# Performance work log

Hardware: AMD Instinct MI355X
Metric: run time of the kernel (lower is better)

Reference implementation:

```python
import jax, jax.numpy as jnp
from jax import lax
import numpy as np

D_MODEL = 1024
BATCH = 1
SEQ = 16384
DEPTH = 2
DEC_BATCH = 32
DEC_SEQ = 8
PAST_LEN = 16384

D_CONV = 3 * D_MODEL // 8
CONV_WIDTH = 31
CONV_STATE = CONV_WIDTH - 1
HEAD_DIM = 64
DIL_GROUPS = ((128, 1), (512, 4), (2048, 16))
HEADS_PER_GROUP = 4
N_HEADS = HEADS_PER_GROUP * len(DIL_GROUPS)
D_ATTN = N_HEADS * HEAD_DIM
Q_BLOCK = 128
N_BUCKETS = 32
MAX_DISTANCE = 2048
D_SGU = 3 * D_MODEL // 8
SGU_GROUPS = 4
CHUNK = 128
D_POOL = 3 * D_MODEL // 8
POOL_WINDOWS = (2, 4, 8, 16)
POOL_STATE = max(POOL_WINDOWS) - 1
D_FF = ((8 * D_MODEL // 3 + 255) // 256) * 256
D_PLE = 256
N_BRANCH = 4
SPLITS = (2 * D_CONV,
          2 * D_CONV + D_ATTN,
          2 * D_CONV + 2 * D_ATTN,
          2 * D_CONV + 3 * D_ATTN,
          2 * D_CONV + 3 * D_ATTN + 2 * D_SGU,
          2 * D_CONV + 3 * D_ATTN + 2 * D_SGU + D_POOL)
D_IN = SPLITS[-1] + N_BRANCH * D_MODEL
EPS = 1e-6
NEG_INF = -1e30


def _rmsnorm(x, g):
    xf = x.astype(jnp.float32)
    y = xf * lax.rsqrt(jnp.mean(xf * xf, axis=-1, keepdims=True) + EPS)
    return (y * g.astype(jnp.float32)).astype(x.dtype)


def _layernorm(x, g, b):
    xf = x.astype(jnp.float32)
    mu = jnp.mean(xf, axis=-1, keepdims=True)
    xc = xf - mu
    y = xc * lax.rsqrt(jnp.mean(xc * xc, axis=-1, keepdims=True) + 1e-5)
    return (y * g.astype(jnp.float32) + b.astype(jnp.float32)).astype(x.dtype)


def _t5_bucket(dist):
    max_exact = N_BUCKETS // 2
    d = np.asarray(dist)
    large = max_exact + (np.log(np.maximum(d, 1) / max_exact)
                         / np.log(MAX_DISTANCE / max_exact)
                         * (N_BUCKETS - max_exact)).astype(np.int64)
    large = np.minimum(large, N_BUCKETS - 1)
    return np.where(d < max_exact, d, large).astype(np.int32)


def _dilated_attention(q, k, v, qidx, offsets, bias):
    B, T, H, hd = q.shape
    qb = Q_BLOCK if T % Q_BLOCK == 0 else T
    nb = T // qb
    offs = jnp.asarray(offsets, jnp.int32)
    bias_t = bias.T.astype(jnp.float32)
    scale = HEAD_DIM ** -0.5

    def block(args):
        qblk, qi = args
        idx = qi[:, None] - offs[None, :]
        valid = idx >= 0
        idx = jnp.maximum(idx, 0)
        kg = jnp.take(k, idx, axis=1)
        vg = jnp.take(v, idx, axis=1)
        s = jnp.einsum("bqhd,bqkhd->bqhk", qblk, kg).astype(jnp.float32) * scale + bias_t
        s = jnp.where(valid[None, :, None, :], s, NEG_INF)
        m = jnp.max(s, axis=-1, keepdims=True)
        p = jnp.exp(s - m)
        den = jnp.sum(p, axis=-1, keepdims=True)
        o = jnp.einsum("bqhk,bqkhd->bqhd", p, vg.astype(jnp.float32)) / den
        return o, (m + jnp.log(den))[..., 0]

    qs = q.reshape(B, nb, qb, H, hd).swapaxes(0, 1)
    qis = qidx.reshape(nb, qb)
    o, lse = lax.map(block, (qs, qis))
    return o.swapaxes(0, 1).reshape(B, T, H, hd), lse.swapaxes(0, 1).reshape(B, T, H)


def _layer(x, pe, prev_conv, prev_pool, prev_kv, pos0, lp, rel_bias):
    B, T, _ = x.shape
    dt = x.dtype
    h = _rmsnorm(x, lp["norm_mix"])
    z = h @ lp["w_in"]
    za, zq, zk, zv, zc, zd, zg = jnp.split(z, SPLITS, axis=-1)

    a, b = jnp.split(za, 2, axis=-1)
    glu = a * jax.nn.sigmoid(b)
    ext = jnp.concatenate([prev_conv.astype(dt), glu], axis=1)
    cv = lax.conv_general_dilated(ext, lp["conv_w"][:, None, :].astype(dt), (1,), "VALID",
                                  dimension_numbers=("NWC", "WIO", "NWC"),
                                  feature_group_count=D_CONV) + lp["conv_b"]
    cv = jax.nn.silu(_layernorm(cv, lp["conv_ln_g"], lp["conv_ln_b"]))
    br_a = cv @ lp["w_a_out"]
    new_conv = ext[:, ext.shape[1] - CONV_STATE:]

    q = _rmsnorm(zq.reshape(B, T, N_HEADS, HEAD_DIM), lp["q_norm"])
    k = _rmsnorm(zk.reshape(B, T, N_HEADS, HEAD_DIM), lp["k_norm"])
    v = zv.reshape(B, T, N_HEADS, HEAD_DIM)
    outs, lses, new_kv = [], [], []
    for gi, (win, dil) in enumerate(DIL_GROUPS):
        hs = slice(gi * HEADS_PER_GROUP, (gi + 1) * HEADS_PER_GROUP)
        kv_new = jnp.stack([k[:, :, hs], v[:, :, hs]], axis=2)
        L = prev_kv[gi].shape[1]
        kv_ext = jnp.concatenate([prev_kv[gi].astype(dt), kv_new], axis=1)
        offsets = dil * np.arange(win // dil + 1)
        bias = rel_bias[_t5_bucket(offsets)][:, hs]
        qidx = L + jnp.arange(T, dtype=jnp.int32)
        o, lse = _dilated_attention(q[:, :, hs], kv_ext[:, :, 0], kv_ext[:, :, 1], qidx, offsets, bias)
        outs.append(o)
        lses.append(lse)
        keep = L if L > 0 else min(win, T)
        new_kv.append(kv_ext[:, kv_ext.shape[1] - keep:])
    alpha = jax.nn.softmax(jnp.stack(lses, axis=0), axis=0)
    o = jnp.sum(alpha[..., None] * jnp.stack(outs, axis=0), axis=0)
    br_b = o.reshape(B, T, HEADS_PER_GROUP * HEAD_DIM).astype(dt) @ lp["w_b_out"]

    u, vv = jnp.split(zc, 2, axis=-1)
    vv = _layernorm(vv, lp["sgu_ln_g"], lp["sgu_ln_b"])
    cl = min(T, CHUNK)
    nc = T // cl
    tril = np.tril(np.ones((cl, cl), dtype=bool))
    ws = jnp.where(tril[None], lp["sgu_w"][:, :cl, :cl], 0)
    vr = vv.reshape(B, nc, cl, SGU_GROUPS, D_SGU // SGU_GROUPS)
    sv = jnp.einsum("gij,bcjgd->bcigd", ws, vr) + lp["sgu_b"][:, :cl].T[None, None, :, :, None]
    br_c = (u * sv.reshape(B, T, D_SGU)) @ lp["w_c_out"]

    P = POOL_STATE
    ext_d = jnp.concatenate([prev_pool.astype(dt), zd], axis=1)
    xf = ext_d.astype(jnp.float32)
    S = jnp.concatenate([jnp.zeros((B, 1, D_POOL), jnp.float32), jnp.cumsum(xf, axis=1)], axis=1)
    pos = pos0 + jnp.arange(T)
    cur = xf[:, P:]
    gw = D_POOL // len(POOL_WINDOWS)
    parts = []
    for j, w in enumerate(POOL_WINDOWS):
        cs = slice(j * gw, (j + 1) * gw)
        win_sum = S[:, P + 1:P + 1 + T, cs] - S[:, P + 1 - w:P + 1 - w + T, cs]
        cnt = jnp.minimum(w, pos + 1).astype(jnp.float32)
        parts.append(win_sum / cnt[None, :, None] - cur[:, :, cs])
    pooled = jnp.stack(parts, axis=2).astype(dt)
    mixed = jnp.einsum("btgc,gcd->btgd", pooled, lp["pool_w"]).reshape(B, T, D_POOL) * lp["pool_scale"]
    br_d = mixed @ lp["w_d_out"]
    new_pool = ext_d[:, ext_d.shape[1] - P:]

    gates = jax.nn.sigmoid(zg.reshape(B, T, N_BRANCH, D_MODEL))
    merged = (gates[:, :, 0] * br_a + gates[:, :, 1] * br_b
              + gates[:, :, 2] * br_c + gates[:, :, 3] * br_d)
    x = x + merged @ lp["w_o"]
    h2 = _rmsnorm(x, lp["norm_ffn"])
    x = x + (jax.nn.silu(h2 @ lp["w_gate"]) * (h2 @ lp["w_up"])) @ lp["w_down"]
    x = x + (pe @ lp["w_ple"]) * jax.nn.sigmoid(_rmsnorm(x, lp["ple_norm"]) @ lp["w_ple_gate"])
    return x, new_kv, new_conv, new_pool, vv


def setup_inputs(seed: int = 0) -> dict:
    key = jax.random.key(seed)
    ks = iter(jax.random.split(key, 64))

    def nrm(shape, scale=1.0):
        return scale * jax.random.normal(next(ks), shape, jnp.float32)

    def gain(shape):
        return 1.0 + 0.05 * nrm(shape)

    lens = [min(w, PAST_LEN) for w, _ in DIL_GROUPS]
    return {
        "x_prompt": nrm((BATCH, SEQ, D_MODEL)),
        "x_sample": nrm((DEC_BATCH, DEC_SEQ, D_MODEL)),
        "cache_kv_w128": nrm((DEPTH, DEC_BATCH, lens[0], 2, HEADS_PER_GROUP, HEAD_DIM)),
        "cache_kv_w512": nrm((DEPTH, DEC_BATCH, lens[1], 2, HEADS_PER_GROUP, HEAD_DIM)),
        "cache_kv_w2048": nrm((DEPTH, DEC_BATCH, lens[2], 2, HEADS_PER_GROUP, HEAD_DIM)),
        "state_conv": nrm((DEPTH, DEC_BATCH, CONV_STATE, D_CONV), 0.5),
        "state_pool": nrm((DEPTH, DEC_BATCH, POOL_STATE, D_POOL)),
        "p_prompt": nrm((DEPTH, BATCH, SEQ, D_PLE)),
        "p_sample": nrm((DEPTH, DEC_BATCH, DEC_SEQ, D_PLE)),
        "rel_bias": nrm((N_BUCKETS, N_HEADS), 0.2),
        "norm_mix": gain((DEPTH, D_MODEL)),
        "w_in": nrm((DEPTH, D_MODEL, D_IN), D_MODEL ** -0.5),
        "conv_w": nrm((DEPTH, CONV_WIDTH, D_CONV), CONV_WIDTH ** -0.5),
        "conv_b": nrm((DEPTH, D_CONV), 0.02),
        "conv_ln_g": gain((DEPTH, D_CONV)),
        "conv_ln_b": nrm((DEPTH, D_CONV), 0.02),
        "w_a_out": nrm((DEPTH, D_CONV, D_MODEL), D_CONV ** -0.5),
        "q_norm": gain((DEPTH, HEAD_DIM)),
        "k_norm": gain((DEPTH, HEAD_DIM)),
        "w_b_out": nrm((DEPTH, HEADS_PER_GROUP * HEAD_DIM, D_MODEL), (HEADS_PER_GROUP * HEAD_DIM) ** -0.5),
        "sgu_ln_g": gain((DEPTH, D_SGU)),
        "sgu_ln_b": nrm((DEPTH, D_SGU), 0.02),
        "sgu_w": nrm((DEPTH, SGU_GROUPS, CHUNK, CHUNK), CHUNK ** -0.5),
        "sgu_b": 1.0 + 0.1 * nrm((DEPTH, SGU_GROUPS, CHUNK)),
        "w_c_out": nrm((DEPTH, D_SGU, D_MODEL), D_SGU ** -0.5),
        "pool_w": nrm((DEPTH, len(POOL_WINDOWS), D_POOL // len(POOL_WINDOWS), D_POOL // len(POOL_WINDOWS)),
                      (D_POOL // len(POOL_WINDOWS)) ** -0.5),
        "pool_scale": 1.0 + 0.1 * nrm((DEPTH, D_POOL)),
        "w_d_out": nrm((DEPTH, D_POOL, D_MODEL), D_POOL ** -0.5),
        "w_o": nrm((DEPTH, D_MODEL, D_MODEL), D_MODEL ** -0.5),
        "norm_ffn": gain((DEPTH, D_MODEL)),
        "w_gate": nrm((DEPTH, D_MODEL, D_FF), D_MODEL ** -0.5),
        "w_up": nrm((DEPTH, D_MODEL, D_FF), D_MODEL ** -0.5),
        "w_down": nrm((DEPTH, D_FF, D_MODEL), D_FF ** -0.5),
        "ple_norm": gain((DEPTH, D_MODEL)),
        "w_ple_gate": nrm((DEPTH, D_MODEL, D_MODEL), D_MODEL ** -0.5),
        "w_ple": nrm((DEPTH, D_PLE, D_MODEL), D_PLE ** -0.5),
    }
# ... rest of the reference not shown
```

## Files before the change

### kernel.hip

```cpp
#include <hip/hip_runtime.h>
#include <hip/hip_cooperative_groups.h>
#include <cstdio>
#include <cstdint>
namespace cg = cooperative_groups;

#ifndef MK_ONE_LAUNCH
#define MK_ONE_LAUNCH 1
#endif

#ifndef REP_P0
#define REP_P0 1
#endif
#ifndef DRY_SUB
#define DRY_SUB -1
#endif
#ifndef P0R_T
#define P0R_T 1
#define P0R_X 1
#define P0R_C 1
#endif
#ifndef REP_Z
#define REP_Z 1
#endif
#ifndef REP_POSTZ
// ... 107 lines not shown
        int wgid = (int)L; { const int q = nwg / NXCD, r = nwg % NXCD, xcd = wgid % NXCD, off = wgid / NXCD; wgid = (xcd < r ? xcd * (q + 1) : r * (q + 1) + (xcd - r) * q) + off; }
        const int nig = wgm * nN, gid = wgid / nig, fm = gid * wgm, gsz = (nM - fm) < wgm ? (nM - fm) : wgm;
        u.pm = fm + ((wgid % nig) % gsz); u.pn = (wgid % nig) / gsz; return true;
    }
    __device__ __forceinline__ void a_ready(const Unit&) const {}
    __device__ __forceinline__ void done(const Unit&) const {}
};


enum EpiMode { EP_Z = 0, EP_BR_FIRST = 1, EP_BR_MID = 2, EP_BR_LAST = 3, EP_RES = 4, EP_GLU = 5, EP_PL = 6, EP_PLE = 7, EP_BRC = 8 };
struct UnitX;
__device__ __forceinline__ void unpackg8(const u32x2 w, float (&g)[8]) {
#pragma unroll
    for (int j = 0; j < 4; ++j) { g[j] = (float)((w.x >> (8 * j)) & 0xffu) + 0.5f; g[4 + j] = (float)((w.y >> (8 * j)) & 0xffu) + 0.5f; }
}
struct Epi {
    static constexpr bool PERM = true, AFTER_DRAIN = false;
    int mode;
    const float* rowss;
    bf16_t* ob; int ldb;
    float* of;
    const float* rin_p; const float* rin_s;
    const bf16_t* rin_b;
    float* rs_out;
    unsigned char* gate8;
    const bf16_t* pl;
    float* mg;
    __device__ __forceinline__ bool needs_rstd() const { return mode == EP_Z || mode == EP_PLE || mode == EP_GLU; }
    __device__ __forceinline__ float row_rstd(int row) const { return rsqrtf(rowss[row] * (1.0f / 1024.0f) + EPS); }
    __device__ __forceinline__ const float* res_base(int row) const { return (row < MP) ? rin_p : (rin_s - (size_t)MP * 1024); }
    __device__ __forceinline__ float epi8(int row, int col, f32x4 v0, f32x4 v1, float r, const float* rbase) const {
        float ss = 0.f;
        if (mode == EP_Z) {
            v0 *= r; v1 *= r;
            if (col < ZG) {
                u32x4 w; w.x = cvt_pk_bf16(v0[0], v0[1]); w.y = cvt_pk_bf16(v0[2], v0[3]); w.z = cvt_pk_bf16(v1[0], v1[1]); w.w = cvt_pk_bf16(v1[2], v1[3]);
                *(u32x4*)(ob + (size_t)row * ldb + col) = w;
            } else if (col < DIN) {
                unsigned q[8];
#pragma unroll
                for (int j = 0; j < 4; ++j) { q[j] = (unsigned)(sigmoidf_(v0[j]) * 256.0f); q[4 + j] = (unsigned)(sigmoidf_(v1[j]) * 256.0f); }
#pragma unroll
                for (int j = 0; j < 8; ++j) q[j] = q[j] > 255u ? 255u : q[j];
                u32x2 w; w.x = q[0] | (q[1] << 8) | (q[2] << 16) | (q[3] << 24); w.y = q[4] | (q[5] << 8) | (q[6] << 16) | (q[7] << 24);
                *(u32x2*)(gate8 + (size_t)row * 4096 + (col - ZG)) = w;
            }
        } else if (mode == EP_BR_FIRST || mode == EP_BR_MID || mode == EP_BR_LAST) {
            float g[8]; unpackg8(*(const u32x2*)(gate8 + (size_t)row * 4096 + col), g);
#pragma unroll
            for (int j = 0; j < 8; ++j) g[j] *= (1.0f / 256.0f);
            v0[0] *= g[0]; v0[1] *= g[1]; v0[2] *= g[2]; v0[3] *= g[3];
            v1[0] *= g[4]; v1[1] *= g[5]; v1[2] *= g[6]; v1[3] *= g[7];
            float* mp = mg + (size_t)row * 1024 + col;
            if (mode != EP_BR_FIRST) { v0 += *(const f32x4*)mp; v1 += *(const f32x4*)(mp + 4); }
            if (mode != EP_BR_LAST) { *(f32x4*)mp = v0; *(f32x4*)(mp + 4) = v1; }
            else {
                u32x4 w; w.x = cvt_pk_bf16(v0[0], v0[1]); w.y = cvt_pk_bf16(v0[2], v0[3]); w.z = cvt_pk_bf16(v1[0], v1[1]); w.w = cvt_pk_bf16(v1[2], v1[3]);
                *(u32x4*)(ob + (size_t)row * ldb + col) = w;
            }
        } else if (mode == EP_RES || mode == EP_PLE) {
            f32x4 x0, x1;
            if (rin_b) { float xr[8]; unpack8(*(const u32x4*)(rin_b + (size_t)row * 1024 + col), xr); x0 = (f32x4){xr[0], xr[1], xr[2], xr[3]}; x1 = (f32x4){xr[4], xr[5], xr[6], xr[7]}; }
            else { const float* rp = rbase + (size_t)row * 1024 + col; x0 = *(const f32x4*)rp; x1 = *(const f32x4*)(rp + 4); }
            if (mode == EP_PLE) {
                float p[8]; unpack8(*(const u32x4*)(pl + (size_t)row * 1024 + col), p);
                v0[0] = p[0] * sigmoidf_(v0[0] * r); v0[1] = p[1] * sigmoidf_(v0[1] * r); v0[2] = p[2] * sigmoidf_(v0[2] * r); v0[3] = p[3] * sigmoidf_(v0[3] * r);
                v1[0] = p[4] * sigmoidf_(v1[0] * r); v1[1] = p[5] * sigmoidf_(v1[1] * r); v1[2] = p[6] * sigmoidf_(v1[2] * r); v1[3] = p[7] * sigmoidf_(v1[3] * r);
            }
            x0 += v0; x1 += v1;
            if (of) { float* op = of + (size_t)row * 1024 + col; *(f32x4*)op = x0; *(f32x4*)(op + 4) = x1; }
            if (ob) {
                u32x4 w; w.x = cvt_pk_bf16(x0[0], x0[1]); w.y = cvt_pk_bf16(x0[2], x0[3]); w.z = cvt_pk_bf16(x1[0], x1[1]); w.w = cvt_pk_bf16(x1[2], x1[3]);
                *(u32x4*)(ob + (size_t)row * ldb + col) = w;
            }
            ss = (x0[0] * x0[0] + x0[1] * x0[1]) + (x0[2] * x0[2] + x0[3] * x0[3]) + (x1[0] * x1[0] + x1[1] * x1[1]) + (x1[2] * x1[2] + x1[3] * x1[3]);
        } else {
            u32x4 w; w.x = cvt_pk_bf16(v0[0], v0[1]); w.y = cvt_pk_bf16(v0[2], v0[3]); w.z = cvt_pk_bf16(v1[0], v1[1]); w.w = cvt_pk_bf16(v1[2], v1[3]);
            *(u32x4*)(ob + (size_t)row * ldb + col) = w;
        }
        return ss;
// ... 86 lines not shown
            }
            if (ssq) { ss += __shfl_xor(ss, 16); ss += __shfl_xor(ss, 32); if (fq == 0) unsafeAtomicAdd(rs_out + row, ss); }
            if (i < 7) {
#pragma unroll
                for (int bj = 0; bj < 2; ++bj) { cb[bj] = nb[bj]; cp[bj] = np[bj]; cf[bj][0] = nf[bj][0]; cf[bj][1] = nf[bj][1]; }
            }
            asm volatile("" ::: "memory");
        }
#undef RES_LOAD
    }
    template <class U>
    __device__ __forceinline__ void operator()(const f32x4 (&acc)[2][2][4][2], const U& u, int wr, int wc, int fr, int fq) const {
        const int rowb = u.pm * BM + wr * 64 + fr;
        const int colb = u.pn * BM + wc * 32 + 8 * fq;
        if (mode == EP_BRC) { brc_store(acc, u.seg, rowb, colb); return; }
        float rs8[8];
        if (needs_rstd()) {
#pragma unroll
            for (int i = 0; i < 8; ++i) rs8[i] = rowss[rowb + (i >> 2) * HALF + (i & 3) * 16];
            __builtin_amdgcn_sched_barrier(0);
#pragma unroll
            for (int i = 0; i < 8; ++i) rs8[i] = rsqrtf(rs8[i] * (1.0f / 1024.0f) + EPS);
        } else {
#pragma unroll
            for (int i = 0; i < 8; ++i) rs8[i] = 1.0f;
        }
        if (mode == EP_GLU) {
            const int colh = u.pn * HALF + wc * 32 + 8 * fq;
#pragma unroll
            for (int ai = 0; ai < 2; ++ai)
// ... 105 lines not shown
#undef PG8_VOFF
#undef PG8_LDA
#undef PG8_LDB
#undef PG8_MMA
#undef PG8_WAIT_V
#undef PG8_WAIT_L
#undef PG8_BAR
#undef PG8_SCHED
#undef PG8_SETUNIT
}

struct SegSched {
    StaticOrder so; int nseg;
    int split_rounds;
    const bf16_t* A0; const bf16_t* B0; int K0;
    const unsigned char* ws; const unsigned char* wl;
    __device__ __forceinline__ bool next(int i, UnitX& u) const {
        const int q = (nseg == 1) ? i : (i >> 2), sg = (nseg == 1) ? 0 : (i & 3);
        Unit b;
        if (split_rounds > 0) {
            const int c = so.c; long L;
            if (c < 128) L = (q < split_rounds) ? (long)c + 128 * q : (long)128 * split_rounds + c + 256 * (q - split_rounds);
            else L = (long)128 * split_rounds + c + 256 * q;
            if (!so.next_at(L, b)) return false;
        } else if (!so.next(q, b)) return false;
        u.pm = b.pm; u.pn = b.pn; u.seg = sg; u.zero_after = (sg == nseg - 1);
        if (nseg == 1) { u.A = A0; u.Bt = B0; u.K = K0; }
        else {
            const size_t ao = sg == 0 ? WS_ACTA : (sg == 1 ? WS_ACTB : (sg == 2 ? WS_ACTC : WS_ACTD));
            const size_t bo = sg == 0 ? W_A : (sg == 1 ? W_B : (sg == 2 ? W_C : W_D));
            u.A = (const bf16_t*)(ws + ao); u.Bt = (const bf16_t*)(wl + bo); u.K = (sg == 1) ? 256 : 384;
        }
        return true;
    }
};
}


__device__ const unsigned char T5_BUCKET[3][132] = {
 {0,1,2,3,4,5,6,7,8,9,10,11,12,13,14,15,16,16,16,16,16,16,17,17,17,17,17,17,17,17,18,18,18,18,18,18,18,18,18,18,19,19,19,19,19,19,19,19,19,19,19,19,19,19,20,20,20,20,20,20,20,20,20,20,20,20,20,20,20,20,20,20,20,21,21,21,21,21,21,21,21,21,21,21,21,21,21,21,21,21,21,21,21,21,21,21,21,21,21,22,22,22,22,22,22,22,22,22,22,22,22,22,22,22,22,22,22,22,22,22,22,22,22,22,22,22,22,22,22,0,0,0},
 {0,4,8,12,16,16,17,17,18,18,19,19,19,19,20,20,20,20,20,21,21,21,21,21,21,22,22,22,22,22,22,22,22,22,23,23,23,23,23,23,23,23,23,23,23,23,24,24,24,24,24,24,24,24,24,24,24,24,24,24,24,24,25,25,25,25,25,25,25,25,25,25,25,25,25,25,25,25,25,25,25,25,25,26,26,26,26,26,26,26,26,26,26,26,26,26,26,26,26,26,26,26,26,26,26,26,26,26,26,26,26,26,26,27,27,27,27,27,27,27,27,27,27,27,27,27,27,27,27,0,0,0},
 {0,16,18,19,20,21,21,22,22,23,23,23,24,24,24,24,25,25,25,25,25,26,26,26,26,26,26,26,26,27,27,27,27,27,27,27,27,27,27,28,28,28,28,28,28,28,28,28,28,28,28,28,29,29,29,29,29,29,29,29,29,29,29,29,29,29,29,29,29,29,30,30,30,30,30,30,30,30,30,30,30,30,30,30,30,30,30,30,30,30,30,30,30,30,30,31,31,31,31,31,31,31,31,31,31,31,31,31,31,31,31,31,31,31,31,31,31,31,31,31,31,31,31,31,31,31,31,31,31,0,0,0}};
// ... 538 lines not shown
            for (int i = CT + 14; i >= 2; --i) lv[i] += lv[i - 2];
#pragma unroll
            for (int q = 0; q < CT; ++q) res[q] = wg >= 1 ? lv[15 + q] : res[q];
#pragma unroll
            for (int i = CT + 14; i >= 4; --i) lv[i] += lv[i - 4];
#pragma unroll
            for (int q = 0; q < CT; ++q) res[q] = wg >= 2 ? lv[15 + q] : res[q];
#pragma unroll
            for (int i = CT + 14; i >= 8; --i) lv[i] += lv[i - 8];
#pragma unroll
            for (int q = 0; q < CT; ++q) res[q] = wg >= 3 ? lv[15 + q] : res[q];
            const int wlen = 2 << wg;
            bf16_t* op = (bf16_t*)(ws + WS_ACTD) + (size_t)(mbase + t0) * 384 + c;
#pragma unroll
            for (int q = 0; q < CT; ++q) {
                const int cnt = (s < 0) ? min(wlen, t0 + q + 1) : wlen;
                const float pv = res[q] / (float)cnt - x[15 + q];
                if (q < nt) op[(size_t)q * 384] = (bf16_t)(cvt_pk_bf16(pv, 0.f) & 0xffffu);
            }
        }
    }
    float lg[6], lb[6];
    { const float* gp = a->in[IN_CLNG] + l * 384 + lane; const float* bp = a->in[IN_CLNB] + l * 384 + lane;
#pragma unroll
      for (int i = 0; i < 6; ++i) { lg[i] = gp[64 * i]; lb[i] = bp[64 * i]; } }
    __syncthreads();
    for (int tt = wave; tt < nt; tt += 8) {
        float x[6]; float sm = 0.f;
#pragma unroll
        for (int i = 0; i < 6; ++i) { x[i] = CV[tt * 384 + lane + 64 * i]; sm += x[i]; }
        const float mean = wave_sum(sm) * (1.0f / 384.0f);
        float sv = 0.f;
// ... 69 lines not shown
constexpr int NU_ATTS = MS * 12 / 8;
constexpr int NU_ATT = NU_ATTP + NU_ATTS;
constexpr int NU_SGU = 128 * 4 + 32 * 4;
constexpr int NU_CONV = MP / CT + 32;
constexpr int NU_MIX = NU_ATT + NU_SGU + NU_CONV;
#ifndef MIX_EXTRA_LO
#define MIX_EXTRA_LO 0
#define MIX_EXTRA_HI 0
#endif

__device__ __forceinline__ void p3_mixer(ArgsP a, LAS unsigned char* lds, int l, int tid, int lane, int wave, int G, int bid) {
    LAS float* tab = (LAS float*)(lds + TAB_OFF);
    for (int i = tid; i < 12 * 132; i += 512) { const int h = i / 132, j = i - h * 132; tab[i] = (j <= 128) ? a->in[IN_RELB][(int)T5_BUCKET[h >> 2][j] * 12 + h] * LOG2E - ATT_C2 : 0.f; }
    __syncthreads();
    const int vcu = (G % 8 == 0) ? (bid % 8) * (G / 8) + bid / 8 : bid;
    for (int u = vcu; u < NU_MIX + (MIX_EXTRA_HI - MIX_EXTRA_LO); u += G) {
        int r = u < NU_MIX ? u : MIX_EXTRA_LO + (u - NU_MIX);
        if (r < NU_ATTP) { attn_mfma_unit(a, lds, l, r, tid, lane, wave, tab); __syncthreads(); continue; } r -= NU_ATTP;
        if (r < NU_ATTS) { const int task = r * 8 + wave; attn_sample_task(a, l, MP + task / 12, task % 12, lane, tab); continue; } r -= NU_ATTS;
        if (r < NU_SGU) { if (r < 512) sgu_mfma_unit(a, l, (r >> 2) * 128, r & 3, lane, wave); else { r -= 512; sgu_unit(a, lds, l, MP + (r >> 2) * 8, 8, r & 3, tid); } continue; } r -= NU_SGU;
        if (r == 0) convpool_unit<true>(a, lds, l, 0, -1, 0, CT, tid, lane, wave); else if (r < MP / CT) convpool_unit<false>(a, lds, l, 0, -1, r * CT, CT, tid, lane, wave); else { r -= MP / CT; convpool_unit<true>(a, lds, l, MP + r * 8, r, 0, 8, tid, lane, wave); }
    }
}


__device__ __forceinline__ void small_gemm_tile(LAS unsigned char* lds, const pg8::Gemm& g, const pg8::Epi& e, int mt, int nt, int tid, int lane, int wave) {
    const int K = g.K, kw = K >> 3, nsteps = kw >> 4;
    const int c = lane & 31, hh = lane >> 5;
    const bf16_t* ap = g.A + (size_t)(MP + 32 * mt + c) * K + wave * kw + 8 * hh;
    const bf16_t* bp = g.Bt + (size_t)(32 * nt + c) * K + wave * kw + 8 * hh;
    f32x16 acc;
#pragma unroll
    for (int i = 0; i < 16; ++i) acc[i] = 0.f;
    for (int s0 = 0; s0 < nsteps; s0 += 8) {
        bf16x8 af[8], bf[8];
#pragma unroll
        for (int i = 0; i < 8; ++i) { const int st = (s0 + i < nsteps) ? s0 + i : nsteps - 1; af[i] = *(const bf16x8*)(ap + 16 * st); bf[i] = *(const bf16x8*)(bp + 16 * st); }
#pragma unroll
        for (int i = 0; i < 8; ++i) { const bf16x8 zz = {0, 0, 0, 0, 0, 0, 0, 0}; const bf16x8 aa = (s0 + i < nsteps) ? af[i] : zz; acc = __builtin_amdgcn_mfma_f32_32x32x16_bf16(bf[i], aa, acc, 0, 0, 0); }
    }
    LAS float* P = (LAS float*)lds;
#pragma unroll
    for (int i = 0; i < 16; ++i) P[(wave * 16 + i) * 64 + lane] = acc[i];
    __syncthreads();
    if (tid < 128) {
        const int m = tid & 31, q4 = tid >> 5;
        f32x4 v0 = {0.f, 0.f, 0.f, 0.f}, v1 = {0.f, 0.f, 0.f, 0.f};
#pragma unroll
        for (int w = 0; w < 8; ++w)
#pragma unroll
            for (int j = 0; j < 4; ++j) { v0[j] += P[(w * 16 + 4 * q4 + j) * 64 + m]; v1[j] += P[(w * 16 + 4 * q4 + j) * 64 + 32 + m]; }
        const int row = MP + 32 * mt + m, col = 32 * nt + 8 * q4;
        const float r = e.needs_rstd() ? e.row_rstd(row) : 1.0f;
        const float ss = e.epi8(row, col, v0, v1, r, e.res_base(row));
        if ((e.mode == pg8::EP_RES || e.mode == pg8::EP_PLE) && e.rs_out) unsafeAtomicAdd(e.rs_out + row, ss);
    }
    __syncthreads();
}

enum { SUB_Z = 0, SUB_POSTZ = 1, SUB_MIX = 2, SUB_COMB = 3, SUB_BR = 4, SUB_WO = 5, SUB_GU = 6, SUB_DN = 7, SUB_PLE = 8, NSUB = 9 };
constexpr int N_PHASES = 1 + 2 * NSUB;
__device__ __forceinline__ int n_passes(int sub) { return sub == SUB_BR ? 4 : (sub == SUB_PLE ? 2 : 1); }
__device__ __forceinline__ void make_pass(ArgsP a, int l, int sub, int p, pg8::Gemm& g, pg8::Epi& e) {
    unsigned char* ws = a->ws; unsigned char* wl = ws + WS_W + (size_t)l * WL;
    float* rs = (float*)(ws + WS_CTL);
    bf16_t* xb = (bf16_t*)(ws + WS_XB); bf16_t* xb2 = (bf16_t*)(ws + WS_XB2); float* xres = (float*)(ws + WS_XRES); bf16_t* z = (bf16_t*)(ws + WS_Z);
    e.mode = 0; e.rowss = nullptr; e.ob = nullptr; e.ldb = 0; e.of = nullptr; e.rin_p = nullptr; e.rin_s = nullptr; e.rin_b = nullptr; e.rs_out = nullptr; e.gate8 = nullptr; e.pl = nullptr; e.mg = nullptr;
    g.M = (sub == SUB_Z || sub == SUB_GU) ? M : MP;
    if (sub == SUB_Z) {
        g.A = xb; g.Bt = (const bf16_t*)(wl + W_IN); g.N = NZ; g.K = D;
        e.mode = pg8::EP_Z; e.rowss = rs + (l == 0 ? RS_MIX0 : RS_MIX1) * RS_STRIDE; e.ob = z; e.ldb = ZP; e.gate8 = ws + WS_ZG8;
    } else if (sub == SUB_BR) {
        g.N = D;
        if (p == 0) { g.A = (const bf16_t*)(ws + WS_ACTA); g.Bt = (const bf16_t*)(wl + W_A); g.K = 384; e.mode = pg8::EP_BR_FIRST; }
        else if (p == 1) { g.A = (const bf16_t*)(ws + WS_ACTB); g.Bt = (const bf16_t*)(wl + W_B); g.K = 256; e.mode = pg8::EP_BR_MID; }
        else if (p == 2) { g.A = (const bf16_t*)(ws + WS_ACTC); g.Bt = (const bf16_t*)(wl + W_C); g.K = 384; e.mode = pg8::EP_BR_MID; }
        else { g.A = (const bf16_t*)(ws + WS_ACTD); g.Bt = (const bf16_t*)(wl + W_D); g.K = 384; e.mode = pg8::EP_BR_LAST; }
        e.gate8 = ws + WS_ZG8 + p * 1024; e.mg = (float*)(ws + WS_MG); e.ob = (bf16_t*)(ws + WS_MGB); e.ldb = D;
    } else if (sub == SUB_WO) {
        g.A = (const bf16_t*)(ws + WS_MGB); g.Bt = (const bf16_t*)(wl + W_O); g.N = D; g.K = D;
        e.mode = pg8::EP_RES; e.ob = xb2; e.ldb = D; e.rs_out = rs + (l == 0 ? RS_FFN0 : RS_FFN1) * RS_STRIDE;
        if (l == 0) { e.rin_p = a->in[IN_XP]; e.rin_s = a->in[IN_XS]; } else e.rin_b = xb;
// ... 81 lines not shown
            if (og + 1u == (tg + 1u) * nx) xb_add(&bar[XB_TOPGEN], 1u);
            else XB_SPIN(xb_ld(&bar[XB_TOPGEN]) == tg, bar);
            __builtin_amdgcn_fence(__ATOMIC_ACQUIRE, "agent");
            xb_add(&bar[XB_XGEN(b.x)], 1u);
            asm volatile("s_waitcnt vmcnt(0)" ::: "memory");
        } else {
            XB_SPIN(xb_ld(&bar[XB_XGEN(b.x)]) == gen, bar);
            __builtin_amdgcn_fence(__ATOMIC_ACQUIRE, "agent");
            asm volatile("s_waitcnt vmcnt(0)" ::: "memory");
        }
    }
    __syncthreads();
}


constexpr int Z0_SPLIT_ROUNDS = 8;
#ifndef WGM_WIDE
#define WGM_WIDE 2
#define WGM_NARROW 8
#endif
__device__ __forceinline__ int phase_reps(int ph, int sub) {
    return ph == 0 ? REP_P0 : sub == SUB_Z ? REP_Z : sub == SUB_POSTZ ? REP_POSTZ : sub == SUB_MIX ? REP_MIX : sub == SUB_COMB ? REP_COMB : sub == SUB_BR ? REP_BR : sub == SUB_GU ? REP_GU : 1;
}
__global__ void __launch_bounds__(512, 2) mega_fwd(Args a) {
    extern __shared__ __attribute__((aligned(16))) unsigned char lds_raw[];
    LAS unsigned char* lds = (LAS unsigned char*)lds_raw;
    const int G = gridDim.x, bid = blockIdx.x;
    const int ph_lo = a.ph_lo, ph_hi = a.ph_hi;
#if MK_XCD_BARRIER
    if (threadIdx.x < 2) ((volatile LAS unsigned*)(lds + LDS_BARST_OFF))[threadIdx.x] = 0u;
    __syncthreads();
    (void)xcd_barrier_post((unsigned*)(((ArgsP)__builtin_amdgcn_kernarg_segment_ptr())->ws + WS_CTL) + CW_BAR, (volatile LAS unsigned*)(lds + LDS_BARST_OFF));
#else
// ... 22 lines not shown
                for (int t8 = bid * 8 + wave; t8 < MP / 8; t8 += G * 8) postz_rows8(ap, l, t8 * 8, lane);
                for (int m = MP + bid * 8 + wave; m < M; m += G * 8) { const PzRow R = postz_load(ap, m, lane); __builtin_amdgcn_sched_barrier(0); (void)postz_row(ap, l, m, lane, R); }
            }
            continue;
        }
        if (sub == SUB_MIX) { p3_mixer(ap, lds, l, tid, lane, wave, G, bid); __syncthreads(); continue; }
        if (sub == SUB_COMB) { for (int rep = 0; rep < REP_COMB; ++rep) {
                int m = bid * 8 + wave; if (m >= M) continue;
                CbRow cur = combine_load(ap, m, lane);
                for (; m < M; m += G * 8) { const int mn = m + G * 8; CbRow nxt = cur; if (mn < M) nxt = combine_load(ap, mn, lane); __builtin_amdgcn_sched_barrier(0); combine_row(ap, m, lane, cur); cur = nxt; }
            } continue; }
        const int np = n_passes(sub);
        const int nrep = phase_reps(ph, sub) + ((DRY_SUB >= 0 && sub == DRY_SUB) ? 1 : 0);
        const int nmain = (sub == SUB_BR ? 1 : np) * nrep;
        for (int pp = 0; pp < nmain; ++pp) {
            const int p = (sub == SUB_BR) ? 0 : pp % np;
            pg8::Gemm g; pg8::Epi e; pg8::SegSched S;
            make_pass(ap, l, sub, p, g, e);
#if DRY_SUB >= 0
            if (sub == DRY_SUB && pp < np) {
                if (e.ob) e.ob = (bf16_t*)(ap->ws + WS_XRES); if (e.of) e.of = (float*)(ap->ws + WS_MG); if (e.rs_out) e.rs_out = (float*)(ap->ws + WS_CTL) + 6 * RS_STRIDE;
            }
#endif
            S.nseg = 1; S.A0 = g.A; S.B0 = g.Bt; S.K0 = g.K; S.ws = ap->ws; S.wl = ap->ws + WS_W + (size_t)l * WL;
            if (sub == SUB_BR) { S.nseg = 4; e.mode = pg8::EP_BRC; }
            S.so.init(g.M, g.N, G, bid, (g.N > D) ? WGM_WIDE : WGM_NARROW);
            S.split_rounds = 0;
            if (G == 256 && sub == SUB_Z && l == 0 && pp == 0) {
                S.split_rounds = Z0_SPLIT_ROUNDS;
            }
            if (G == 256 && (sub == SUB_Z || sub == SUB_GU) && pp == 0 && !(sub == SUB_Z && l == 0)) {
                const int nwg = (g.M / 256) * (g.N / 256), rem = nwg - (nwg / G) * G;
                if (bid >= rem) {
                    const int k = bid - rem, Q = (sub == SUB_Z) ? STAG_Q_Z : STAG_Q_GU;
                    const int base = ((sub == SUB_GU) ? STAG_TOT_Z : 0) + l * (STAG_TOT_Z + STAG_TOT_GU);
                    const int lo = base + Q * (k * (k - 1) / 2);
                    cache_copy_range(ap, lo, lo + Q * k, tid, 512);
                }
            }
            const bool has_small = (sub != SUB_BR && g.M == MP);
            const bool small_first = has_small && ((bid >> 3) & 1);
#pragma unroll 1
            for (int step = 0; step < 2; ++step) {
                if ((step == 0) != small_first) pg8::gemm_phase<pg8::Epi, pg8::SegSched, true>(lds, S, e, tid);
                else if (has_small) { for (int tile = bid; tile < 256; tile += G) small_gemm_tile(lds, g, e, tile >> 5, tile & 31, tid, lane, wave); }
            }
        }
        if (sub == SUB_BR) {
            for (int pp = 0; pp < 4 * nrep; ++pp) {
                pg8::Gemm g; pg8::Epi e; make_pass(ap, l, sub, pp & 3, g, e);
                for (int tile = bid; tile < 256; tile += G) small_gemm_tile(lds, g, e, tile >> 5, tile & 31, tid, lane, wave);
            }
        }
    }
}

extern "C" void kernel_launch(void* const* d_in, const int* in_sizes, int n_in, void* d_out, int out_size, void* d_ws, size_t ws_size, hipStream_t stream) {
    static int grid = 0;
    if (grid == 0) {
        if (n_in != 36 || (size_t)out_size != O_END || ws_size < WS_END) { fprintf(stderr, "kernel_launch: unexpected shapes: n_in %d out %d ws %zu (need %zu)\n", n_in, out_size, ws_size, (size_t)WS_END); grid = -1; return; }
        int dev = 0, cus = 0, per_cu = 0;
        if (hipGetDevice(&dev) != hipSuccess || hipDeviceGetAttribute(&cus, hipDeviceAttributeMultiprocessorCount, dev) != hipSuccess) { grid = -1; return; }
        if (hipFuncSetAttribute((const void*)mega_fwd, hipFuncAttributeMaxDynamicSharedMemorySize, LDS_BYTES) != hipSuccess) { fprintf(stderr, "kernel_launch: hipFuncSetAttribute failed\n"); grid = -1; return; }
        if (hipOccupancyMaxActiveBlocksPerMultiprocessor(&per_cu, (const void*)mega_fwd, 512, LDS_BYTES) != hipSuccess || per_cu < 1) { fprintf(stderr, "kernel_launch: occupancy query says %d blocks per CU\n", per_cu); per_cu = 1; }
        (void)hipGetLastError();
        grid = cus;
    }
// ... 18 lines not shown
```

Measured before the change: 2.080 ms.

## Fuse PLE passes, merge branch small-GEMMs, prefetch residuals, retune scheduling

```diff
diff --git a/kernel.hip b/kernel.hip
--- a/kernel.hip
+++ b/kernel.hip
@@ -145,11 +145,13 @@
 #pragma unroll
     for (int j = 0; j < 4; ++j) { g[j] = (float)((w.x >> (8 * j)) & 0xffu) + 0.5f; g[4 + j] = (float)((w.y >> (8 * j)) & 0xffu) + 0.5f; }
 }
+struct EpiPre { bool hp, hx; f32x4 p0, p1, x0, x1; };
 struct Epi {
     static constexpr bool PERM = true, AFTER_DRAIN = false;
     int mode;
     const float* rowss;
     bf16_t* ob; int ldb;
+    bf16_t* ob2;
     float* of;
     const float* rin_p; const float* rin_s;
     const bf16_t* rin_b;
@@ -160,7 +162,7 @@
     __device__ __forceinline__ bool needs_rstd() const { return mode == EP_Z || mode == EP_PLE || mode == EP_GLU; }
     __device__ __forceinline__ float row_rstd(int row) const { return rsqrtf(rowss[row] * (1.0f / 1024.0f) + EPS); }
     __device__ __forceinline__ const float* res_base(int row) const { return (row < MP) ? rin_p : (rin_s - (size_t)MP * 1024); }
-    __device__ __forceinline__ float epi8(int row, int col, f32x4 v0, f32x4 v1, float r, const float* rbase) const {
+    __device__ __forceinline__ float epi8(int row, int col, f32x4 v0, f32x4 v1, float r, const float* rbase, const EpiPre pre = EpiPre{false, false, {0.f, 0.f, 0.f, 0.f}, {0.f, 0.f, 0.f, 0.f}, {0.f, 0.f, 0.f, 0.f}, {0.f, 0.f, 0.f, 0.f}}) const {
         float ss = 0.f;
         if (mode == EP_Z) {
             v0 *= r; v1 *= r;
@@ -191,10 +193,13 @@
             }
         } else if (mode == EP_RES || mode == EP_PLE) {
             f32x4 x0, x1;
-            if (rin_b) { float xr[8]; unpack8(*(const u32x4*)(rin_b + (size_t)row * 1024 + col), xr); x0 = (f32x4){xr[0], xr[1], xr[2], xr[3]}; x1 = (f32x4){xr[4], xr[5], xr[6], xr[7]}; }
+            if (pre.hx) { x0 = pre.x0; x1 = pre.x1; }
+            else if (rin_b) { float xr[8]; unpack8(*(const u32x4*)(rin_b + (size_t)row * 1024 + col), xr); x0 = (f32x4){xr[0], xr[1], xr[2], xr[3]}; x1 = (f32x4){xr[4], xr[5], xr[6], xr[7]}; }
             else { const float* rp = rbase + (size_t)row * 1024 + col; x0 = *(const f32x4*)rp; x1 = *(const f32x4*)(rp + 4); }
             if (mode == EP_PLE) {
-                float p[8]; unpack8(*(const u32x4*)(pl + (size_t)row * 1024 + col), p);
+                float p[8];
+                if (pre.hp) { p[0] = pre.p0[0]; p[1] = pre.p0[1]; p[2] = pre.p0[2]; p[3] = pre.p0[3]; p[4] = pre.p1[0]; p[5] = pre.p1[1]; p[6] = pre.p1[2]; p[7] = pre.p1[3]; }
+                else unpack8(*(const u32x4*)(pl + (size_t)row * 1024 + col), p);
                 v0[0] = p[0] * sigmoidf_(v0[0] * r); v0[1] = p[1] * sigmoidf_(v0[1] * r); v0[2] = p[2] * sigmoidf_(v0[2] * r); v0[3] = p[3] * sigmoidf_(v0[3] * r);
                 v1[0] = p[4] * sigmoidf_(v1[0] * r); v1[1] = p[5] * sigmoidf_(v1[1] * r); v1[2] = p[6] * sigmoidf_(v1[2] * r); v1[3] = p[7] * sigmoidf_(v1[3] * r);
             }
@@ -311,6 +316,21 @@
         const int rowb = u.pm * BM + wr * 64 + fr;
         const int colb = u.pn * BM + wc * 32 + 8 * fq;
         if (mode == EP_BRC) { brc_store(acc, u.seg, rowb, colb); return; }
+        if (ob2 != nullptr && u.seg == 1) {
+#pragma unroll
+            for (int ai = 0; ai < 2; ++ai)
+#pragma unroll
+                for (int m = 0; m < 4; ++m) {
+                    const int row = rowb + ai * HALF + m * 16;
+#pragma unroll
+                    for (int bj = 0; bj < 2; ++bj) {
+                        const f32x4 v0 = acc[ai][bj][m][0], v1 = acc[ai][bj][m][1];
+                        u32x4 w; w.x = cvt_pk_bf16(v0[0], v0[1]); w.y = cvt_pk_bf16(v0[2], v0[3]); w.z = cvt_pk_bf16(v1[0], v1[1]); w.w = cvt_pk_bf16(v1[2], v1[3]);
+                        *(u32x4*)(ob2 + (size_t)row * 1024 + colb + bj * HALF) = w;
+                    }
+                }
+            return;
+        }
         float rs8[8];
         if (needs_rstd()) {
 #pragma unroll
@@ -446,9 +466,10 @@
     StaticOrder so; int nseg;
     int split_rounds;
     const bf16_t* A0; const bf16_t* B0; int K0;
+    const bf16_t* A1; const bf16_t* B1; int K1;
     const unsigned char* ws; const unsigned char* wl;
     __device__ __forceinline__ bool next(int i, UnitX& u) const {
-        const int q = (nseg == 1) ? i : (i >> 2), sg = (nseg == 1) ? 0 : (i & 3);
+        const int q = (nseg == 1) ? i : (nseg == 2 ? (i >> 1) : (i >> 2)), sg = (nseg == 1) ? 0 : (nseg == 2 ? ((i & 1) ^ 1) : (i & 3));
         Unit b;
         if (split_rounds > 0) {
             const int c = so.c; long L;
@@ -456,8 +477,9 @@
             else L = (long)128 * split_rounds + c + 256 * q;
             if (!so.next_at(L, b)) return false;
         } else if (!so.next(q, b)) return false;
-        u.pm = b.pm; u.pn = b.pn; u.seg = sg; u.zero_after = (sg == nseg - 1);
-        if (nseg == 1) { u.A = A0; u.Bt = B0; u.K = K0; }
+        u.pm = b.pm; u.pn = b.pn; u.seg = sg; u.zero_after = (nseg == 2) || (sg == nseg - 1);
+        if (nseg == 1 || (nseg == 2 && sg == 0)) { u.A = A0; u.Bt = B0; u.K = K0; }
+        else if (nseg == 2) { u.A = A1; u.Bt = B1; u.K = K1; }
         else {
             const size_t ao = sg == 0 ? WS_ACTA : (sg == 1 ? WS_ACTB : (sg == 2 ? WS_ACTC : WS_ACTD));
             const size_t bo = sg == 0 ? W_A : (sg == 1 ? W_B : (sg == 2 ? W_C : W_D));
@@ -1026,8 +1048,9 @@
             bf16_t* op = (bf16_t*)(ws + WS_ACTD) + (size_t)(mbase + t0) * 384 + c;
 #pragma unroll
             for (int q = 0; q < CT; ++q) {
-                const int cnt = (s < 0) ? min(wlen, t0 + q + 1) : wlen;
-                const float pv = res[q] / (float)cnt - x[15 + q];
+                float inv = 1.0f / (float)wlen;
+                if constexpr (EDGE) { const int cnt = (s < 0) ? min(wlen, t0 + q + 1) : wlen; inv = 1.0f / (float)cnt; }
+                const float pv = res[q] * inv - x[15 + q];
                 if (q < nt) op[(size_t)q * 384] = (bf16_t)(cvt_pk_bf16(pv, 0.f) & 0xffffu);
             }
         }
@@ -1127,9 +1150,12 @@
     for (int i = tid; i < 12 * 132; i += 512) { const int h = i / 132, j = i - h * 132; tab[i] = (j <= 128) ? a->in[IN_RELB][(int)T5_BUCKET[h >> 2][j] * 12 + h] * LOG2E - ATT_C2 : 0.f; }
     __syncthreads();
     const int vcu = (G % 8 == 0) ? (bid % 8) * (G / 8) + bid / 8 : bid;
-    for (int u = vcu; u < NU_MIX + (MIX_EXTRA_HI - MIX_EXTRA_LO); u += G) {
+    const int nmine = (NU_MIX + (MIX_EXTRA_HI - MIX_EXTRA_LO) - vcu + G - 1) / G;
+    const bool rev = (G % 8 == 0) && (bid & 1);
+    for (int k = 0; k < nmine; ++k) {
+        const int u = vcu + (rev ? nmine - 1 - k : k) * G;
         int r = u < NU_MIX ? u : MIX_EXTRA_LO + (u - NU_MIX);
-        if (r < NU_ATTP) { attn_mfma_unit(a, lds, l, r, tid, lane, wave, tab); __syncthreads(); continue; } r -= NU_ATTP;
+        if (r < NU_ATTP) { __syncthreads(); attn_mfma_unit(a, lds, l, r, tid, lane, wave, tab); __syncthreads(); continue; } r -= NU_ATTP;
         if (r < NU_ATTS) { const int task = r * 8 + wave; attn_sample_task(a, l, MP + task / 12, task % 12, lane, tab); continue; } r -= NU_ATTS;
         if (r < NU_SGU) { if (r < 512) sgu_mfma_unit(a, l, (r >> 2) * 128, r & 3, lane, wave); else { r -= 512; sgu_unit(a, lds, l, MP + (r >> 2) * 8, 8, r & 3, tid); } continue; } r -= NU_SGU;
         if (r == 0) convpool_unit<true>(a, lds, l, 0, -1, 0, CT, tid, lane, wave); else if (r < MP / CT) convpool_unit<false>(a, lds, l, 0, -1, r * CT, CT, tid, lane, wave); else { r -= MP / CT; convpool_unit<true>(a, lds, l, MP + r * 8, r, 0, 8, tid, lane, wave); }
@@ -1137,9 +1163,24 @@
 }
 
 
-__device__ __forceinline__ void small_gemm_tile(LAS unsigned char* lds, const pg8::Gemm& g, const pg8::Epi& e, int mt, int nt, int tid, int lane, int wave) {
+__device__ __forceinline__ void small_gemm_tile(LAS unsigned char* lds, const pg8::Gemm& g, const pg8::Epi& e, const pg8::Gemm& gp, const bool g2, int mt, int nt, int tid, int lane, int wave) {
     const int K = g.K, kw = K >> 3, nsteps = kw >> 4;
     const int c = lane & 31, hh = lane >> 5;
+    const bool resid = (e.mode == pg8::EP_RES || e.mode == pg8::EP_PLE);
+    const int erow = MP + 32 * mt + (tid & 31), ecol = 32 * nt + 8 * ((tid >> 5) & 3);
+    u32x4 xpb = {0u, 0u, 0u, 0u}; f32x4 xpf0 = {0.f, 0.f, 0.f, 0.f}, xpf1 = {0.f, 0.f, 0.f, 0.f}; float rsq = 1.0f;
+    if (tid < 128 && resid) {
+        if (e.rin_b) xpb = *(const u32x4*)(e.rin_b + (size_t)erow * 1024 + ecol);
+        else { const float* rp = e.res_base(erow) + (size_t)erow * 1024 + ecol; xpf0 = *(const f32x4*)rp; xpf1 = *(const f32x4*)(rp + 4); }
+        if (e.needs_rstd()) rsq = e.rowss[erow];
+    }
+    bf16x8 a2[2], b2[2];
+    {   const bf16x8 zz = {0, 0, 0, 0, 0, 0, 0, 0}; a2[0] = zz; a2[1] = zz; b2[0] = zz; b2[1] = zz; }
+    if (g2) {
+        const bf16_t* ap2 = gp.A + (size_t)(MP + 32 * mt + c) * DPLE + wave * 32 + 8 * hh; const bf16_t* bp2 = gp.Bt + (size_t)(32 * nt + c) * DPLE + wave * 32 + 8 * hh;
+        a2[0] = *(const bf16x8*)ap2; a2[1] = *(const bf16x8*)(ap2 + 16); b2[0] = *(const bf16x8*)bp2; b2[1] = *(const bf16x8*)(bp2 + 16);
+    }
+    __builtin_amdgcn_sched_barrier(0);
     const bf16_t* ap = g.A + (size_t)(MP + 32 * mt + c) * K + wave * kw + 8 * hh;
     const bf16_t* bp = g.Bt + (size_t)(32 * nt + c) * K + wave * kw + 8 * hh;
     f32x16 acc;
@@ -1153,32 +1194,115 @@
         for (int i = 0; i < 8; ++i) { const bf16x8 zz = {0, 0, 0, 0, 0, 0, 0, 0}; const bf16x8 aa = (s0 + i < nsteps) ? af[i] : zz; acc = __builtin_amdgcn_mfma_f32_32x32x16_bf16(bf[i], aa, acc, 0, 0, 0); }
     }
     LAS float* P = (LAS float*)lds;
+    LAS float* P2 = P + 8 * 16 * 64;
 #pragma unroll
     for (int i = 0; i < 16; ++i) P[(wave * 16 + i) * 64 + lane] = acc[i];
+    if (g2) {
+        f32x16 acc2;
+#pragma unroll
+        for (int i = 0; i < 16; ++i) acc2[i] = 0.f;
+        acc2 = __builtin_amdgcn_mfma_f32_32x32x16_bf16(b2[0], a2[0], acc2, 0, 0, 0); acc2 = __builtin_amdgcn_mfma_f32_32x32x16_bf16(b2[1], a2[1], acc2, 0, 0, 0);
+#pragma unroll
+        for (int i = 0; i < 16; ++i) P2[(wave * 16 + i) * 64 + lane] = acc2[i];
+    }
     __syncthreads();
     if (tid < 128) {
         const int m = tid & 31, q4 = tid >> 5;
+        float pv[8];
+#pragma unroll
+        for (int j = 0; j < 8; ++j) pv[j] = 0.f;
+        if (g2) {
+#pragma unroll
+            for (int w = 0; w < 8; ++w)
+#pragma unroll
+                for (int j = 0; j < 4; ++j) { pv[j] += P2[(w * 16 + 4 * q4 + j) * 64 + m]; pv[4 + j] += P2[(w * 16 + 4 * q4 + j) * 64 + 32 + m]; }
+        }
         f32x4 v0 = {0.f, 0.f, 0.f, 0.f}, v1 = {0.f, 0.f, 0.f, 0.f};
 #pragma unroll
         for (int w = 0; w < 8; ++w)
 #pragma unroll
             for (int j = 0; j < 4; ++j) { v0[j] += P[(w * 16 + 4 * q4 + j) * 64 + m]; v1[j] += P[(w * 16 + 4 * q4 + j) * 64 + 32 + m]; }
         const int row = MP + 32 * mt + m, col = 32 * nt + 8 * q4;
-        const float r = e.needs_rstd() ? e.row_rstd(row) : 1.0f;
-        const float ss = e.epi8(row, col, v0, v1, r, e.res_base(row));
+        float ss;
+        if (resid) {
+            pg8::EpiPre pre; pre.hp = g2; pre.hx = true;
+            pre.p0 = (f32x4){pv[0], pv[1], pv[2], pv[3]}; pre.p1 = (f32x4){pv[4], pv[5], pv[6], pv[7]};
+            if (e.rin_b) { pre.x0 = (f32x4){bf_lo(xpb.x), bf_hi(xpb.x), bf_lo(xpb.y), bf_hi(xpb.y)}; pre.x1 = (f32x4){bf_lo(xpb.z), bf_hi(xpb.z), bf_lo(xpb.w), bf_hi(xpb.w)}; }
+            else { pre.x0 = xpf0; pre.x1 = xpf1; }
+            const float r = e.needs_rstd() ? rsqrtf(rsq * (1.0f / 1024.0f) + EPS) : 1.0f;
+            ss = e.epi8(row, col, v0, v1, r, nullptr, pre);
+        } else {
+            const float r = e.needs_rstd() ? e.row_rstd(row) : 1.0f;
+            ss = e.epi8(row, col, v0, v1, r, e.res_base(row));
+        }
         if ((e.mode == pg8::EP_RES || e.mode == pg8::EP_PLE) && e.rs_out) unsafeAtomicAdd(e.rs_out + row, ss);
+    }
+    __syncthreads();
+}
+
+__device__ __forceinline__ void small_br_tile(LAS unsigned char* lds, ArgsP a, int l, int mt, int nt, int tid, int lane, int wave) {
+    unsigned char* ws = a->ws; const unsigned char* wl = ws + WS_W + (size_t)l * WL;
+    const int c = lane & 31, hh = lane >> 5;
+    const int row = MP + 32 * mt + c;
+    bf16x8 af[11], bf[11]; unsigned gq[4][4];
+    const unsigned char* gz = ws + WS_ZG8 + (size_t)row * 4096 + 32 * nt + 4 * hh;
+#pragma unroll
+    for (int sg = 0; sg < 4; ++sg) {
+        const int K = (sg == 1) ? 256 : 384, kw = K >> 3, nsteps = kw >> 4, base = (sg == 0) ? 0 : (sg == 1 ? 3 : (sg == 2 ? 5 : 8));
+        const size_t ao = sg == 0 ? WS_ACTA : (sg == 1 ? WS_ACTB : (sg == 2 ? WS_ACTC : WS_ACTD));
+        const size_t bo = sg == 0 ? W_A : (sg == 1 ? W_B : (sg == 2 ? W_C : W_D));
+        const bf16_t* ap = (const bf16_t*)(ws + ao) + (size_t)row * K + wave * kw + 8 * hh;
+        const bf16_t* bp = (const bf16_t*)(wl + bo) + (size_t)(32 * nt + c) * K + wave * kw + 8 * hh;
+#pragma unroll
+        for (int i = 0; i < 3; ++i) if (i < nsteps) { af[base + i] = *(const bf16x8*)(ap + 16 * i); bf[base + i] = *(const bf16x8*)(bp + 16 * i); }
+#pragma unroll
+        for (int q = 0; q < 4; ++q) gq[sg][q] = *(const unsigned*)(gz + sg * 1024 + 8 * q);
+    }
+    __builtin_amdgcn_sched_barrier(0);
+    f32x16 tot;
+#pragma unroll
+    for (int i = 0; i < 16; ++i) tot[i] = 0.f;
+#pragma unroll
+    for (int sg = 0; sg < 4; ++sg) {
+        const int nsteps = (sg == 1) ? 2 : 3, base = (sg == 0) ? 0 : (sg == 1 ? 3 : (sg == 2 ? 5 : 8));
+        f32x16 acc;
+#pragma unroll
+        for (int i = 0; i < 16; ++i) acc[i] = 0.f;
+#pragma unroll
+        for (int i = 0; i < 3; ++i) if (i < nsteps) acc = __builtin_amdgcn_mfma_f32_32x32x16_bf16(bf[base + i], af[base + i], acc, 0, 0, 0);
+#pragma unroll
+        for (int q = 0; q < 4; ++q)
+#pragma unroll
+            for (int j = 0; j < 4; ++j) tot[4 * q + j] += acc[4 * q + j] * ((float)((gq[sg][q] >> (8 * j)) & 0xffu) + 0.5f);
+    }
+    LAS float* P = (LAS float*)lds;
+#pragma unroll
+    for (int i = 0; i < 16; ++i) P[(wave * 16 + i) * 64 + lane] = tot[i];
+    __syncthreads();
+    if (tid < 128) {
+        const int m = tid & 31, q4 = tid >> 5;
+        float v[8];
+#pragma unroll
+        for (int j = 0; j < 8; ++j) v[j] = 0.f;
+#pragma unroll
+        for (int w = 0; w < 8; ++w)
+#pragma unroll
+            for (int j = 0; j < 4; ++j) { v[j] += P[(w * 16 + 4 * q4 + j) * 64 + m]; v[4 + j] += P[(w * 16 + 4 * q4 + j) * 64 + 32 + m]; }
+#pragma unroll
+        for (int j = 0; j < 8; ++j) v[j] *= (1.0f / 256.0f);
+        *(u32x4*)((bf16_t*)(ws + WS_MGB) + (size_t)(MP + 32 * mt + m) * D + 32 * nt + 8 * q4) = pack8(v);
     }
     __syncthreads();
 }
 
 enum { SUB_Z = 0, SUB_POSTZ = 1, SUB_MIX = 2, SUB_COMB = 3, SUB_BR = 4, SUB_WO = 5, SUB_GU = 6, SUB_DN = 7, SUB_PLE = 8, NSUB = 9 };
 constexpr int N_PHASES = 1 + 2 * NSUB;
-__device__ __forceinline__ int n_passes(int sub) { return sub == SUB_BR ? 4 : (sub == SUB_PLE ? 2 : 1); }
+__device__ __forceinline__ int n_passes(int sub) { return sub == SUB_BR ? 4 : 1; }
 __device__ __forceinline__ void make_pass(ArgsP a, int l, int sub, int p, pg8::Gemm& g, pg8::Epi& e) {
     unsigned char* ws = a->ws; unsigned char* wl = ws + WS_W + (size_t)l * WL;
     float* rs = (float*)(ws + WS_CTL);
     bf16_t* xb = (bf16_t*)(ws + WS_XB); bf16_t* xb2 = (bf16_t*)(ws + WS_XB2); float* xres = (float*)(ws + WS_XRES); bf16_t* z = (bf16_t*)(ws + WS_Z);
-    e.mode = 0; e.rowss = nullptr; e.ob = nullptr; e.ldb = 0; e.of = nullptr; e.rin_p = nullptr; e.rin_s = nullptr; e.rin_b = nullptr; e.rs_out = nullptr; e.gate8 = nullptr; e.pl = nullptr; e.mg = nullptr;
+    e.mode = 0; e.rowss = nullptr; e.ob = nullptr; e.ob2 = nullptr; e.ldb = 0; e.of = nullptr; e.rin_p = nullptr; e.rin_s = nullptr; e.rin_b = nullptr; e.rs_out = nullptr; e.gate8 = nullptr; e.pl = nullptr; e.mg = nullptr;
     g.M = (sub == SUB_Z || sub == SUB_GU) ? M : MP;
     if (sub == SUB_Z) {
         g.A = xb; g.Bt = (const bf16_t*)(wl + W_IN); g.N = NZ; g.K = D;
@@ -1290,9 +1414,9 @@
 }
 
 
-constexpr int Z0_SPLIT_ROUNDS = 8;
+constexpr int Z0_SPLIT_ROUNDS = 7;
 #ifndef WGM_WIDE
-#define WGM_WIDE 2
+#define WGM_WIDE 4
 #define WGM_NARROW 8
 #endif
 __device__ __forceinline__ int phase_reps(int ph, int sub) {
@@ -1345,16 +1469,20 @@
         const int nrep = phase_reps(ph, sub) + ((DRY_SUB >= 0 && sub == DRY_SUB) ? 1 : 0);
         const int nmain = (sub == SUB_BR ? 1 : np) * nrep;
         for (int pp = 0; pp < nmain; ++pp) {
-            const int p = (sub == SUB_BR) ? 0 : pp % np;
+            const int p = (sub == SUB_BR) ? 0 : (sub == SUB_PLE ? 1 : pp % np);
             pg8::Gemm g; pg8::Epi e; pg8::SegSched S;
             make_pass(ap, l, sub, p, g, e);
+            pg8::Gemm g2 = g; pg8::Epi e2 = e;
+            if (sub == SUB_PLE) make_pass(ap, l, SUB_PLE, 0, g2, e2);
 #if DRY_SUB >= 0
             if (sub == DRY_SUB && pp < np) {
                 if (e.ob) e.ob = (bf16_t*)(ap->ws + WS_XRES); if (e.of) e.of = (float*)(ap->ws + WS_MG); if (e.rs_out) e.rs_out = (float*)(ap->ws + WS_CTL) + 6 * RS_STRIDE;
             }
 #endif
             S.nseg = 1; S.A0 = g.A; S.B0 = g.Bt; S.K0 = g.K; S.ws = ap->ws; S.wl = ap->ws + WS_W + (size_t)l * WL;
+            S.A1 = g2.A; S.B1 = g2.Bt; S.K1 = g2.K;
             if (sub == SUB_BR) { S.nseg = 4; e.mode = pg8::EP_BRC; }
+            if (sub == SUB_PLE) { S.nseg = 2; e.ob2 = e2.ob; }
             S.so.init(g.M, g.N, G, bid, (g.N > D) ? WGM_WIDE : WGM_NARROW);
             S.split_rounds = 0;
             if (G == 256 && sub == SUB_Z && l == 0 && pp == 0) {
@@ -1374,14 +1502,14 @@
 #pragma unroll 1
             for (int step = 0; step < 2; ++step) {
                 if ((step == 0) != small_first) pg8::gemm_phase<pg8::Epi, pg8::SegSched, true>(lds, S, e, tid);
-                else if (has_small) { for (int tile = bid; tile < 256; tile += G) small_gemm_tile(lds, g, e, tile >> 5, tile & 31, tid, lane, wave); }
+                else if (has_small) {
+                    for (int tile = bid; tile < 256; tile += G) small_gemm_tile(lds, g, e, g2, sub == SUB_PLE, tile >> 5, tile & 31, tid, lane, wave);
+                }
             }
         }
         if (sub == SUB_BR) {
-            for (int pp = 0; pp < 4 * nrep; ++pp) {
-                pg8::Gemm g; pg8::Epi e; make_pass(ap, l, sub, pp & 3, g, e);
-                for (int tile = bid; tile < 256; tile += G) small_gemm_tile(lds, g, e, tile >> 5, tile & 31, tid, lane, wave);
-            }
+            for (int pp = 0; pp < nrep; ++pp)
+                for (int tile = bid; tile < 256; tile += G) small_br_tile(lds, ap, l, tile >> 5, tile & 31, tid, lane, wave);
         }
     }
 }
```

Result: no change. 2.071 ms (-0.4%).
